# Kernel tuning notes

Measured on AMD Instinct MI355X. Metric: run time of the kernel, lower is better.

The kernel has to match this reference:

```python
import math, functools
import jax, jax.numpy as jnp
from jax import lax

D_MODEL = 1024
BATCH = 8
SEQ = 2048
DEPTH = 1
DEC_BATCH = 128
DEC_SEQ = 4
PAST_LEN = 8192

D_SSM = 512
SSM_GROUP = 16
N_GROUPS = D_SSM // SSM_GROUP
STATE_DIM = 64
N_HEADS = 8
N_KV = 2
HEAD_DIM = 64
Q_GROUP = N_HEADS // N_KV
D_ATTN = N_HEADS * HEAD_DIM
KV_DIM = N_KV * HEAD_DIM
WINDOW = 128
BLOCK = WINDOW
D_FF = 2816
CONV_W = 3
LN_EPS = 1e-5
ALPHA = (2 * DEPTH) ** 0.25
BETA = (8 * DEPTH) ** -0.25
D_IN = D_SSM + D_ATTN + 2 * KV_DIM + 2 * D_MODEL
SPLITS = [D_SSM, D_SSM + D_ATTN, D_SSM + D_ATTN + KV_DIM, D_SSM + D_ATTN + 2 * KV_DIM, D_SSM + D_ATTN + 2 * KV_DIM + D_MODEL]


def layer_norm(x, g, b):
    xf = x.astype(jnp.float32)
    mu = jnp.mean(xf, -1, keepdims=True)
    var = jnp.mean(jnp.square(xf - mu), -1, keepdims=True)
    return ((xf - mu) * lax.rsqrt(var + LN_EPS) * g + b).astype(x.dtype)


def sink_attend(q, k, v, mask, sinks):
    s = jnp.einsum('...qkgd,...skd->...kgqs', q, k).astype(jnp.float32) * (HEAD_DIM ** -0.5)
    s = jnp.where(mask, s, -jnp.inf)
    sink = sinks.astype(jnp.float32).reshape(N_KV, Q_GROUP, 1, 1)
    m = jnp.maximum(jnp.max(s, -1, keepdims=True), sink)
    p = jnp.exp(s - m)
    p = (p / (jnp.sum(p, -1, keepdims=True) + jnp.exp(sink - m))).astype(v.dtype)
    return jnp.einsum('...kgqs,...skd->...qkgd', p, v)


def window_attn_prompt(q, k, v, sinks):
    B, L = q.shape[:2]
    nb = L // BLOCK
    qb = q.reshape(B, nb, BLOCK, N_KV, Q_GROUP, HEAD_DIM)

    def band(t):
        tb = t.reshape(B, nb, BLOCK, N_KV, HEAD_DIM)
        prev = jnp.pad(tb, ((0, 0), (1, 0), (0, 0), (0, 0), (0, 0)))[:, :-1]
        return jnp.concatenate([prev, tb], axis=2)

    kb, vb = band(k), band(v)
    qi = jnp.arange(BLOCK)[:, None]
    sj = jnp.arange(2 * BLOCK)[None, :]
    rel = qi + BLOCK - sj
    local = (rel >= 0) & (rel < WINDOW)
    has_prev = (jnp.arange(nb) > 0)[:, None, None] | (sj >= BLOCK)[None]
    mask = (local[None] & has_prev)[:, None, None]
    o = sink_attend(qb, kb, vb, mask, sinks)
    return o.reshape(B, L, D_ATTN), k[:, -WINDOW:], v[:, -WINDOW:]


def window_attn_sample(q, k, v, sinks, k_cache, v_cache):
    B, T = q.shape[:2]
    W = k_cache.shape[1]
    kk = jnp.concatenate([k_cache.astype(k.dtype), k], axis=1)
    vv = jnp.concatenate([v_cache.astype(v.dtype), v], axis=1)
    qpos = jnp.arange(T)[:, None]
    kpos = jnp.arange(W + T)[None, :] - W
    mask = (kpos <= qpos) & (qpos - kpos < WINDOW)
    o = sink_attend(q, kk, vv, mask, sinks)
    return o.reshape(B, T, D_ATTN), kk[:, -W:], vv[:, -W:]


def s5_scan(u, h0_re, h0_im, lam_re, lam_im, log_dt, b_re, b_im, c_re, c_im, d_skip):
    f32 = jnp.float32
    Bsz, L, _ = u.shape
    uf = u.astype(f32)
    lr, li = lam_re.astype(f32), lam_im.astype(f32)
    dt = jnp.exp(log_dt.astype(f32))[:, None]
    mag = jnp.exp(lr * dt)
    ang = li * dt
    ab_re, ab_im = mag * jnp.cos(ang), mag * jnp.sin(ang)
    den = lr * lr + li * li
    nr = ab_re - 1.0
    coef_re = (nr * lr + ab_im * li) / den
    coef_im = (ab_im * lr - nr * li) / den
    br, bi = b_re.astype(f32), b_im.astype(f32)
    bb_re = coef_re[..., None] * br - coef_im[..., None] * bi
    bb_im = coef_re[..., None] * bi + coef_im[..., None] * br
    ug = uf.reshape(Bsz, L, N_GROUPS, SSM_GROUP)
    x_re = jnp.einsum('blgc,gpc->blgp', ug, bb_re)
    x_im = jnp.einsum('blgc,gpc->blgp', ug, bb_im)
    h_re, h_im = h0_re.astype(f32), h0_im.astype(f32)
    x_re = x_re.at[:, 0].add(ab_re * h_re - ab_im * h_im)
    x_im = x_im.at[:, 0].add(ab_re * h_im + ab_im * h_re)
    a_re = jnp.broadcast_to(ab_re, x_re.shape)
    a_im = jnp.broadcast_to(ab_im, x_im.shape)

    def combine(l, r):
        ar1, ai1, br1, bi1 = l
        ar2, ai2, br2, bi2 = r
        return (ar1 * ar2 - ai1 * ai2, ar1 * ai2 + ai1 * ar2,
                ar2 * br1 - ai2 * bi1 + br2, ar2 * bi1 + ai2 * br1 + bi2)

    _, _, s_re, s_im = lax.associative_scan(combine, (a_re, a_im, x_re, x_im), axis=1)
    y = (jnp.einsum('blgp,gcp->blgc', s_re, c_re.astype(f32))
         - jnp.einsum('blgp,gcp->blgc', s_im, c_im.astype(f32)))
    y = y.reshape(Bsz, L, D_SSM) + d_skip.astype(f32) * uf
    return y.astype(u.dtype), s_re[:, -1], s_im[:, -1]


def conv_glu_ffn(x, conv_state, w_up, conv_w, conv_b, w_down):
    L = x.shape[1]
    a, g = jnp.split(x @ w_up, 2, axis=-1)
    ext = jnp.concatenate([conv_state.astype(a.dtype), a], axis=1)
    conv = conv_b
    for j in range(CONV_W):
        conv = conv + ext[:, j:j + L] * conv_w[j]
    h = jax.nn.gelu(conv) * g
    return h @ w_down, ext[:, -(CONV_W - 1):]


def hybrid_layer(x, attn_fn, h_re, h_im, conv_state, lp):
    Bsz, L, _ = x.shape
    u, q, k, v, g_s, g_a = jnp.split(x @ lp['w_in'], SPLITS, axis=-1)
    y, h_re_new, h_im_new = s5_scan(u, h_re, h_im, lp['lam_re'], lp['lam_im'], lp['log_dt'],
                                    lp['b_re'], lp['b_im'], lp['c_re'], lp['c_im'], lp['d'])
    ya, yb = jnp.split(jax.nn.gelu(y) @ lp['w_glu'], 2, axis=-1)
    branch_s = ya * jax.nn.sigmoid(yb)
    q = q.reshape(Bsz, L, N_KV, Q_GROUP, HEAD_DIM)
    k = k.reshape(Bsz, L, N_KV, HEAD_DIM)
    v = v.reshape(Bsz, L, N_KV, HEAD_DIM)
    o, k_new, v_new = attn_fn(q, k, v, lp['sinks'])
    branch_a = o @ lp['w_attn_br']
    merged = jax.nn.sigmoid(g_s) * branch_s + jax.nn.sigmoid(g_a) * branch_a
    x = layer_norm(ALPHA * x + merged @ lp['w_o'], lp['ln1_g'], lp['ln1_b'])
    f, conv_new = conv_glu_ffn(x, conv_state, lp['w_up'], lp['conv_w'], lp['conv_b'], lp['w_down'])
    x = layer_norm(ALPHA * x + f, lp['ln2_g'], lp['ln2_b'])
    return x, k_new, v_new, h_re_new, h_im_new, conv_new


def setup_inputs(seed: int = 0) -> dict:
    key = jax.random.key(seed)
    ks = jax.random.split(key, 32)
    f32 = jnp.float32

    def nrm(k, shape, scale):
        return jax.random.normal(k, shape, f32) * scale

    win = min(WINDOW, PAST_LEN)
    pidx = jnp.arange(STATE_DIM, dtype=f32)
    return {
        'x_prompt': nrm(ks[0], (BATCH, SEQ, D_MODEL), 1.0),
        'x_sample': nrm(ks[1], (DEC_BATCH, DEC_SEQ, D_MODEL), 1.0),
        'cache_k_win': nrm(ks[2], (DEPTH, DEC_BATCH, win, N_KV, HEAD_DIM), 1.0),
        'cache_v_win': nrm(ks[3], (DEPTH, DEC_BATCH, win, N_KV, HEAD_DIM), 1.0),
        'state_ssm_re': nrm(ks[4], (DEPTH, DEC_BATCH, N_GROUPS, STATE_DIM), 0.1),
        'state_ssm_im': nrm(ks[5], (DEPTH, DEC_BATCH, N_GROUPS, STATE_DIM), 0.1),
        'state_ffn_conv': nrm(ks[6], (DEPTH, DEC_BATCH, CONV_W - 1, D_FF), 1.0),
        'w_in': nrm(ks[7], (DEPTH, D_MODEL, D_IN), D_MODEL ** -0.5),
        'ssm_lam_re': -0.5 * jnp.exp(nrm(ks[8], (DEPTH, N_GROUPS, STATE_DIM), 0.05)),
        'ssm_lam_im': math.pi * pidx + nrm(ks[9], (DEPTH, N_GROUPS, STATE_DIM), 0.05),
        'ssm_log_dt': jax.random.uniform(ks[10], (DEPTH, N_GROUPS), f32, math.log(1e-3), math.log(1e-1)),
        'ssm_b_re': nrm(ks[11], (DEPTH, N_GROUPS, STATE_DIM, SSM_GROUP), (2 * SSM_GROUP) ** -0.5),
        'ssm_b_im': nrm(ks[12], (DEPTH, N_GROUPS, STATE_DIM, SSM_GROUP), (2 * SSM_GROUP) ** -0.5),
        'ssm_c_re': nrm(ks[13], (DEPTH, N_GROUPS, SSM_GROUP, STATE_DIM), (2 * STATE_DIM) ** -0.5),
        'ssm_c_im': nrm(ks[14], (DEPTH, N_GROUPS, SSM_GROUP, STATE_DIM), (2 * STATE_DIM) ** -0.5),
        'ssm_d': nrm(ks[15], (DEPTH, D_SSM), 1.0),
        'w_glu': nrm(ks[16], (DEPTH, D_SSM, 2 * D_MODEL), D_SSM ** -0.5),
        'attn_sinks': nrm(ks[17], (DEPTH, N_HEADS), 0.5),
        'w_attn_br': nrm(ks[18], (DEPTH, D_ATTN, D_MODEL), D_ATTN ** -0.5),
        'w_o': nrm(ks[19], (DEPTH, D_MODEL, D_MODEL), BETA * D_MODEL ** -0.5),
        'ln1_g': 1.0 + nrm(ks[20], (DEPTH, D_MODEL), 0.02),
        'ln1_b': nrm(ks[21], (DEPTH, D_MODEL), 0.02),
        'w_up': nrm(ks[22], (DEPTH, D_MODEL, 2 * D_FF), D_MODEL ** -0.5),
        'conv_w': nrm(ks[23], (DEPTH, CONV_W, D_FF), CONV_W ** -0.5),
        'conv_b': nrm(ks[24], (DEPTH, D_FF), 0.02),
        'w_down': nrm(ks[25], (DEPTH, D_FF, D_MODEL), BETA * D_FF ** -0.5),
        'ln2_g': 1.0 + nrm(ks[26], (DEPTH, D_MODEL), 0.02),
        'ln2_b': nrm(ks[27], (DEPTH, D_MODEL), 0.02),
    }


def reference(x_prompt, x_sample, cache_k_win, cache_v_win, state_ssm_re, state_ssm_im, state_ffn_conv,
              w_in, ssm_lam_re, ssm_lam_im, ssm_log_dt, ssm_b_re, ssm_b_im, ssm_c_re, ssm_c_im, ssm_d,
              w_glu, attn_sinks, w_attn_br, w_o, ln1_g, ln1_b, w_up, conv_w, conv_b, w_down, ln2_g, ln2_b):
    yp, ys = x_prompt, x_sample
    kp_l, vp_l, hrp_l, hip_l, cp_l = [], [], [], [], []
    ks_l, vs_l, hrs_l, his_l, cs_l = [], [], [], [], []
    for i in range(DEPTH):
        lp = {'w_in': w_in[i], 'lam_re': ssm_lam_re[i], 'lam_im': ssm_lam_im[i], 'log_dt': ssm_log_dt[i],
              'b_re': ssm_b_re[i], 'b_im': ssm_b_im[i], 'c_re': ssm_c_re[i], 'c_im': ssm_c_im[i], 'd': ssm_d[i],
              'w_glu': w_glu[i], 'sinks': attn_sinks[i], 'w_attn_br': w_attn_br[i], 'w_o': w_o[i],
              'ln1_g': ln1_g[i], 'ln1_b': ln1_b[i], 'w_up': w_up[i], 'conv_w': conv_w[i], 'conv_b': conv_b[i],
              'w_down': w_down[i], 'ln2_g': ln2_g[i], 'ln2_b': ln2_b[i]}
        h0 = jnp.zeros((yp.shape[0], N_GROUPS, STATE_DIM), jnp.float32)
        c0 = jnp.zeros((yp.shape[0], CONV_W - 1, D_FF), yp.dtype)
        yp, kp, vp, hrp, hip, cp = hybrid_layer(yp, window_attn_prompt, h0, h0, c0, lp)
        attn_s = functools.partial(window_attn_sample, k_cache=cache_k_win[i], v_cache=cache_v_win[i])
        ys, kss, vss, hrs, his, css = hybrid_layer(ys, attn_s, state_ssm_re[i], state_ssm_im[i],
                                                  state_ffn_conv[i], lp)
        kp_l.append(kp); vp_l.append(vp); hrp_l.append(hrp); hip_l.append(hip); cp_l.append(cp)
        ks_l.append(kss); vs_l.append(vss); hrs_l.append(hrs); his_l.append(his); cs_l.append(css)
    return (yp, ys,
            jnp.stack(kp_l), jnp.stack(vp_l), jnp.stack(ks_l), jnp.stack(vs_l),
            jnp.stack(hrp_l), jnp.stack(hip_l), jnp.stack(hrs_l), jnp.stack(his_l),
            jnp.stack(cp_l), jnp.stack(cs_l))
```

## Files before the change

### kernel.hip

```cpp
#include <hip/hip_runtime.h>
#include <hip/hip_cooperative_groups.h>
#include <cstdio>
#include <cstdint>
namespace cg = cooperative_groups;

typedef unsigned short bf16_t;
typedef short bf16x8 __attribute__((ext_vector_type(8)));
typedef short bf16x4 __attribute__((ext_vector_type(4)));
typedef float f32x4 __attribute__((ext_vector_type(4)));
typedef unsigned u32x2 __attribute__((ext_vector_type(2)));
typedef unsigned u32x4 __attribute__((ext_vector_type(4)));

constexpr int MP = 16384, MS = 512, MT = MP + MS;
constexpr int DM = 1024, DIN = 3328, PW = 3072, DFF = 2816;
constexpr int NRB = MP / 64;
constexpr float ALPHA_F = 1.189207115002721f;
constexpr float LN_EPS_F = 1e-5f;

constexpr size_t O_YP = 0, O_YS = 16777216, O_KP = 17301504, O_VP = 17432576, O_KS = 17563648, O_VS = 19660800,
                 O_HRP = 21757952, O_HIP = 21774336, O_HRS = 21790720, O_HIS = 22052864, O_CP = 22315008, O_CS = 22360064;

constexpr size_t OFF_P = 0;
constexpr size_t OFF_H = 0;
constexpr size_t OFF_B = (size_t)MT * PW * 2;
constexpr size_t OFF_GY = OFF_B, OFF_O = OFF_B + (size_t)MT * 512 * 2;
constexpr size_t OFF_C = OFF_B + (size_t)MT * DM * 2;
constexpr size_t OFF_MG = OFF_C;
constexpr size_t OFF_X1B = OFF_C + (size_t)MT * DM * 2;
constexpr size_t OFF_KP = OFF_C + (size_t)MT * DM * 2;
constexpr size_t OFF_VTP = OFF_KP + (size_t)8 * 2048 * 128 * 2;
constexpr size_t OFF_KS = OFF_VTP + (size_t)8 * 2048 * 128 * 2;
constexpr size_t OFF_VTS = OFF_KS + (size_t)128 * 144 * 128 * 2;
constexpr size_t OFF_W = OFF_C + (size_t)MT * DM * 4;
constexpr size_t OFF_WIN = OFF_W;
constexpr size_t OFF_WGLU = OFF_WIN + (size_t)DIN * 1024 * 2;
constexpr size_t OFF_WATT = OFF_WGLU + (size_t)2048 * 512 * 2;
constexpr size_t OFF_WO = OFF_WATT + (size_t)1024 * 512 * 2;
constexpr size_t OFF_WUP = OFF_WO + (size_t)1024 * 1024 * 2;
constexpr size_t OFF_WDN = OFF_WUP + (size_t)5632 * 1024 * 2;
constexpr size_t OFF_SSM = OFF_WDN + (size_t)1024 * DFF * 2;
constexpr size_t OFF_AR = OFF_SSM, OFF_AI = OFF_SSM + 8192, OFF_BB = OFF_SSM + 16384;
constexpr size_t OFF_E = OFF_BB + 131072;
constexpr size_t OFF_HA0 = OFF_E + (size_t)8 * 32 * 16 * 128 * 4;
constexpr size_t OFF_HG0 = OFF_HA0 + (size_t)NRB * 2 * DFF * 4;
constexpr size_t OFF_HA1 = OFF_HG0 + (size_t)NRB * 2 * DFF * 4;
constexpr size_t WS_END = OFF_HA1 + (size_t)NRB * 2 * DFF * 4;
static_assert(OFF_VTS + (size_t)128 * 144 * 128 * 2 <= OFF_W, "KV overlay overflow");
static_assert(WS_END <= (size_t)256 * 1024 * 1024, "workspace too large");

constexpr size_t OFF_BAR = WS_END;
constexpr size_t WS_TOTAL = OFF_BAR + 16384;
static_assert(WS_TOTAL <= (size_t)256 * 1024 * 1024, "workspace too large");
constexpr size_t OFF_SLAB_WO = OFF_P;
constexpr size_t OFF_SLAB_DN = OFF_B;
static_assert((size_t)11 * MS * DM * 4 <= (size_t)MT * DM * 2, "down slabs must fit the X1b region");
constexpr size_t OFF_SLAB_GLU = OFF_KP;
constexpr size_t OFF_SLAB_ATT = OFF_KP + (size_t)4 * MS * 2048 * 4;
static_assert(OFF_SLAB_ATT + (size_t)4 * MS * DM * 4 <= OFF_W, "GLU/attn slabs must fit the dead K/V + x1 region");
constexpr size_t OFF_PRE1 = OFF_B;
constexpr size_t OFF_PRE2 = OFF_C;
constexpr int GEMM_LDS = 131072;
constexpr int LDS_BYTES = GEMM_LDS + 16;
constexpr int NTHR = 512, NWAVE = 8;

struct Params {
  const float* in[28];
  float* out;
  unsigned char* ws;
};

typedef __bf16 bf16v2_t __attribute__((ext_vector_type(2)));
typedef float f32x2 __attribute__((ext_vector_type(2)));
__device__ __forceinline__ unsigned pk2(float lo, float hi) { f32x2 v = {lo, hi}; bf16v2_t b = __builtin_convertvector(v, bf16v2_t); return __builtin_bit_cast(unsigned, b); }
__device__ __forceinline__ bf16_t f2bf(float x) { return (bf16_t)(pk2(x, 0.f) & 0xffffu); }
__device__ __forceinline__ float bf2f(unsigned v16) { return __uint_as_float(v16 << 16); }
__device__ __forceinline__ float bflo(unsigned w) { return __uint_as_float(w << 16); }
__device__ __forceinline__ float bfhi(unsigned w) { return __uint_as_float(w & 0xffff0000u); }
__device__ __forceinline__ float rcp_nr(float d) { const float r = __builtin_amdgcn_rcpf(d); return fmaf(r, fmaf(-d, r, 1.f), r); }
__device__ __forceinline__ float sigmoidf_(float x) { return rcp_nr(1.f + __expf(fminf(-x, 80.f))); }
__device__ __forceinline__ float gelu_tanh(float x) { float z = 1.5957691216057308f * (x + 0.044715f * x * x * x); return x * rcp_nr(1.f + __expf(fminf(-z, 80.f))); }
__device__ __forceinline__ float wave_sum(float v) {
#pragma unroll
  for (int o = 1; o < 64; o <<= 1) v += __shfl_xor(v, o);
  return v;
}
__device__ __forceinline__ u32x2 pk4(f32x4 v) { u32x2 r; r.x = pk2(v.x, v.y); r.y = pk2(v.z, v.w); return r; }
__device__ __forceinline__ f32x4 unpk4(u32x2 w) { f32x4 r; r.x = bflo(w.x); r.y = bfhi(w.x); r.z = bflo(w.y); r.w = bfhi(w.y); return r; }


#define LAS __attribute__((address_space(3)))
namespace pg8 {
constexpr int BM = 256, BK = 64, HALF = 128, HTB = HALF * BK * 2, NXCD = 8, WGM = 8;
__device__ __forceinline__ int lds_byte(int r, int c) { const int st = (r >> 4) * 2 + (c >> 5), rr = r & 15, cc = c & 31, ob = rr * 64 + cc * 2; return st * 1024 + (ob ^ (((ob >> 9) & 1) << 5)); }
__device__ __forceinline__ void stage_rc(int b, int& R, int& C) { const int st = b / 1024, sb = b % 1024, swz = sb ^ (((sb >> 9) & 1) << 5); R = (st >> 1) * 16 + swz / 64; C = (st & 1) * 32 + (swz % 64) / 2; }
struct Unit { int pm, pn, k0, nk, slice; };
struct StaticOrder {
    int nM, nN, nwg, G, c;
    __device__ __forceinline__ void init(int M, int N, int G_, int c_) { nM = M / BM; nN = N / BM; nwg = nM * nN; G = G_; c = c_; }
    int nsplit, nslice_items, nt, glu;
    __device__ __forceinline__ bool next(int i, int& pm, int& pn, int& k0, int& nk, int& slice, int& src) const {
        const long L = (long)i * G + c;
        pm = 0; pn = 0; k0 = 0; nk = nt; slice = -1; src = 0;
        if (L < nwg) {
            int wgid = (int)L; { const int q = nwg / NXCD, r = nwg % NXCD, xcd = wgid % NXCD, off = wgid / NXCD; wgid = (xcd < r ? xcd * (q + 1) : r * (q + 1) + (xcd - r) * q) + off; }
            const int nig = WGM * nN, gid = wgid / nig, fm = gid * WGM, gsz = (nM - fm) < WGM ? (nM - fm) : WGM;
            pm = fm + ((wgid % nig) % gsz); pn = (wgid % nig) / gsz; return true;
        }
        if (nsplit == 0) return false;
        int sidx = (int)(L - nwg);
        if (sidx >= nslice_items) return false;
        int ncol = nN;
        if (glu && sidx >= 64) { sidx -= 64; src = 1; ncol = 4; }
        const int tl = sidx / nsplit; slice = sidx - tl * nsplit; pm = 64 + tl / ncol; pn = tl % ncol; nk = nt / nsplit; k0 = slice * nk; return true;
    }
};
}

enum { EPI_IN = 0, EPI_GLU = 1, EPI_ATT = 2, EPI_WO = 3, EPI_UP = 4, EPI_DOWN = 5 };

__device__ __forceinline__ float dpp_ror1(float v) { return __int_as_float(__builtin_amdgcn_update_dpp(0, __float_as_int(v), 0x121, 0xf, 0xf, false)); }
__device__ __forceinline__ float dpp_ror2(float v) { return __int_as_float(__builtin_amdgcn_update_dpp(0, __float_as_int(v), 0x122, 0xf, 0xf, false)); }
__device__ __forceinline__ float dpp_shr1_old(float old, float v) { return __int_as_float(__builtin_amdgcn_update_dpp(__float_as_int(old), __float_as_int(v), 0x111, 0xf, 0xf, false)); }
__device__ __forceinline__ float dpp_shr2_old(float old, float v) { return __int_as_float(__builtin_amdgcn_update_dpp(__float_as_int(old), __float_as_int(v), 0x112, 0xf, 0xf, false)); }
__device__ __forceinline__ f32x4 shr1v(f32x4 o, f32x4 v) { return f32x4{dpp_shr1_old(o.x, v.x), dpp_shr1_old(o.y, v.y), dpp_shr1_old(o.z, v.z), dpp_shr1_old(o.w, v.w)}; }
__device__ __forceinline__ f32x4 shr2v(f32x4 o, f32x4 v) { return f32x4{dpp_shr2_old(o.x, v.x), dpp_shr2_old(o.y, v.y), dpp_shr2_old(o.z, v.z), dpp_shr2_old(o.w, v.w)}; }
__device__ __forceinline__ f32x4 ror1v(f32x4 v) { return f32x4{dpp_ror1(v.x), dpp_ror1(v.y), dpp_ror1(v.z), dpp_ror1(v.w)}; }
__device__ __forceinline__ f32x4 ror2v(f32x4 v) { return f32x4{dpp_ror2(v.x), dpp_ror2(v.y), dpp_ror2(v.z), dpp_ror2(v.w)}; }

template <int EPI>
__device__ __forceinline__ void epilogue(const Params& p, f32x4 (&acc)[2][2][4][2], const int pm, const int pn, const int wr, const int wc, const int fr, const int fq) {
  unsigned char* ws = p.ws;
  bf16_t* P = (bf16_t*)(ws + OFF_P);
  if constexpr (EPI == EPI_IN) {
    bf16_t* Kp = (bf16_t*)(ws + OFF_KP); bf16_t* Ks = (bf16_t*)(ws + OFF_KS);
    bf16_t* Vtp = (bf16_t*)(ws + OFF_VTP); bf16_t* Vts = (bf16_t*)(ws + OFF_VTS);
#pragma unroll
    for (int bj = 0; bj < 2; ++bj) {
      const int col0 = pn * 256 + bj * 128;
#pragma unroll
      for (int ai = 0; ai < 2; ++ai)
#pragma unroll
        for (int m = 0; m < 4; ++m) {
          const int row = pm * 256 + ai * 128 + wr * 64 + m * 16 + fr;
#pragma unroll
          for (int n = 0; n < 2; ++n) {
            const int col = col0 + wc * 32 + n * 16 + fq * 4;
            f32x4 v = acc[ai][bj][m][n];
            if (col0 < 1024) {
              *(u32x2*)(P + (size_t)row * PW + col) = pk4(v);
            } else if (col0 >= 1280) {
              v.x = sigmoidf_(v.x); v.y = sigmoidf_(v.y); v.z = sigmoidf_(v.z); v.w = sigmoidf_(v.w);
              *(u32x2*)(P + (size_t)row * PW + col - 256) = pk4(v);
            } else if (col0 == 1024) {
              const int cc = col - 1024;
              if (row < MP) {
                *(u32x2*)(Kp + (size_t)row * 128 + cc) = pk4(v);
                const int pos = row & 2047;
                if (pos >= 1920) *(f32x4*)(p.out + O_KP + ((size_t)(row >> 11) * 128 + (pos - 1920)) * 128 + cc) = v;
              } else {
                const int s = row - MP, b = s >> 2, tt = s & 3;
                *(u32x2*)(Ks + ((size_t)b * 144 + 128 + tt) * 128 + cc) = pk4(v);
                *(f32x4*)(p.out + O_KS + ((size_t)b * 128 + 124 + tt) * 128 + cc) = v;
              }
            } else {
              const int cc = col - 1152, kv = cc >> 6, d = cc & 63;
              if (row < MP) {
                const int b = row >> 11, pos = row & 2047;
                bf16_t* dst = Vtp + ((size_t)(b * 2 + kv) * 64 + d) * 2048 + pos;
                dst[0] = f2bf(v.x); dst[2048] = f2bf(v.y); dst[4096] = f2bf(v.z); dst[6144] = f2bf(v.w);
                if (pos >= 1920) *(f32x4*)(p.out + O_VP + ((size_t)b * 128 + (pos - 1920)) * 128 + cc) = v;
              } else {
                const int s = row - MP, b = s >> 2, tt = s & 3;
                bf16_t* dst = Vts + ((size_t)(b * 2 + kv) * 64 + d) * 144 + 128 + tt;
                dst[0] = f2bf(v.x); dst[144] = f2bf(v.y); dst[288] = f2bf(v.z); dst[432] = f2bf(v.w);
                *(f32x4*)(p.out + O_VS + ((size_t)b * 128 + 124 + tt) * 128 + cc) = v;
              }
            }
          }
        }
    }
  } else if constexpr (EPI == EPI_GLU) {
    bf16_t* Mg = (bf16_t*)(ws + OFF_MG);
#pragma unroll
    for (int ai = 0; ai < 2; ++ai)
#pragma unroll
      for (int m = 0; m < 4; ++m) {
        const int row = pm * 256 + ai * 128 + wr * 64 + m * 16 + fr;
#pragma unroll
        for (int bj = 0; bj < 2; ++bj) {
          const int j0 = pn * 128 + bj * 64 + wc * 16 + fq * 4;
          const f32x4 ya = acc[ai][bj][m][0], yb = acc[ai][bj][m][1];
          const f32x4 gs = unpk4(*(const u32x2*)(P + (size_t)row * PW + 1024 + j0));
          f32x4 sv;
          sv.x = gs.x * ya.x * sigmoidf_(yb.x); sv.y = gs.y * ya.y * sigmoidf_(yb.y);
          sv.z = gs.z * ya.z * sigmoidf_(yb.z); sv.w = gs.w * ya.w * sigmoidf_(yb.w);
          *(u32x2*)(Mg + (size_t)row * DM + j0) = pk4(sv);
        }
      }
  } else if constexpr (EPI == EPI_ATT) {
    bf16_t* Mg = (bf16_t*)(ws + OFF_MG);
#pragma unroll
    for (int ai = 0; ai < 2; ++ai)
#pragma unroll
      for (int m = 0; m < 4; ++m) {
        const int row = pm * 256 + ai * 128 + wr * 64 + m * 16 + fr;
#pragma unroll
        for (int bj = 0; bj < 2; ++bj)
#pragma unroll
          for (int n = 0; n < 2; ++n) {
            const int col = pn * 256 + bj * 128 + wc * 32 + n * 16 + fq * 4;
            const f32x4 ga = unpk4(*(const u32x2*)(P + (size_t)row * PW + 2048 + col));
            const f32x4 sv = unpk4(*(const u32x2*)(Mg + (size_t)row * DM + col));
            f32x4 v = acc[ai][bj][m][n];
            v.x = sv.x + ga.x * v.x; v.y = sv.y + ga.y * v.y; v.z = sv.z + ga.z * v.z; v.w = sv.w + ga.w * v.w;
            *(u32x2*)(Mg + (size_t)row * DM + col) = pk4(v);
          }
      }
  } else if constexpr (EPI == EPI_WO || EPI == EPI_DOWN) {
    const bf16_t* X1b = (const bf16_t*)(ws + OFF_X1B);
#pragma unroll
    for (int ai = 0; ai < 2; ++ai)
#pragma unroll
      for (int m = 0; m < 4; ++m) {
        const int row = pm * 256 + ai * 128 + wr * 64 + m * 16 + fr;
#pragma unroll
        for (int bj = 0; bj < 2; ++bj)
#pragma unroll
          for (int n = 0; n < 2; ++n) {
            const int col = pn * 256 + bj * 128 + wc * 32 + n * 16 + fq * 4;
            f32x4 x;
            if constexpr (EPI == EPI_WO) x = *(const f32x4*)(p.in[0] + (size_t)row * DM + col);
            else x = unpk4(*(const u32x2*)(X1b + (size_t)row * DM + col));
            f32x4 v = acc[ai][bj][m][n];
            v.x += ALPHA_F * x.x; v.y += ALPHA_F * x.y; v.z += ALPHA_F * x.z; v.w += ALPHA_F * x.w;
            *(u32x2*)((bf16_t*)(ws + (EPI == EPI_WO ? OFF_PRE1 : OFF_PRE2)) + (size_t)row * DM + col) = pk4(v);
          }
      }
  } else {
    bf16_t* H = (bf16_t*)(ws + OFF_H);
    float* HA0 = (float*)(ws + OFF_HA0); float* HG0 = (float*)(ws + OFF_HG0); float* HA1 = (float*)(ws + OFF_HA1);
    const bool prompt = (pm < MP / 256);
#pragma unroll
    for (int bj = 0; bj < 2; ++bj) {
      const int j0 = pn * 128 + bj * 64 + wc * 16 + fq * 4;
      const f32x4 w0 = *(const f32x4*)(p.in[23] + j0), w1 = *(const f32x4*)(p.in[23] + DFF + j0), w2 = *(const f32x4*)(p.in[23] + 2 * DFF + j0);
      const f32x4 cb = *(const f32x4*)(p.in[24] + j0);
#pragma unroll
      for (int ai = 0; ai < 2; ++ai) {
        const int rblk = pm * 256 + ai * 128 + wr * 64;
#pragma unroll
        for (int m = 0; m < 4; ++m) {
          const int row = rblk + m * 16 + fr;
          const f32x4 a0 = acc[ai][bj][m][0], g = acc[ai][bj][m][1];
          f32x4 am1, am2; bool defer = false;
          if (prompt) {
            f32x4 o1 = f32x4{0.f, 0.f, 0.f, 0.f}, o2 = o1;
            if (m > 0) { o1 = ror1v(acc[ai][bj][m > 0 ? m - 1 : 0][0]); o2 = ror2v(acc[ai][bj][m > 0 ? m - 1 : 0][0]); }
            am1 = shr1v(o1, a0); am2 = shr2v(o2, a0);
            if (m == 0 && fr < 2 && (row & 2047) >= 2) defer = true;
            if (m == 3 && fr >= 14) *(f32x4*)(HA1 + ((size_t)(rblk >> 6) * 2 + (fr - 14)) * DFF + j0) = a0;
            const int pos = row & 2047;
            if (pos >= 2046) *(f32x4*)(p.out + O_CP + ((size_t)(row >> 11) * 2 + (pos - 2046)) * DFF + j0) = a0;
          } else {
            const int sidx = row - MP, b = sidx >> 2, tt = sidx & 3;
            const f32x4 st0 = *(const f32x4*)(p.in[6] + ((size_t)b * 2 + 0) * DFF + j0);
            const f32x4 st1 = *(const f32x4*)(p.in[6] + ((size_t)b * 2 + 1) * DFF + j0);
            const f32x4 s1 = ror1v(a0), s2 = ror2v(a0);
            am1 = (tt >= 1) ? s1 : st1;
            am2 = (tt >= 2) ? s2 : ((tt == 1) ? st1 : st0);
            if (tt >= 2) *(f32x4*)(p.out + O_CS + ((size_t)b * 2 + (tt - 2)) * DFF + j0) = a0;
          }
          if (!defer) {
            f32x4 h;
            h.x = gelu_tanh(cb.x + w0.x * am2.x + w1.x * am1.x + w2.x * a0.x) * g.x;
            h.y = gelu_tanh(cb.y + w0.y * am2.y + w1.y * am1.y + w2.y * a0.y) * g.y;
            h.z = gelu_tanh(cb.z + w0.z * am2.z + w1.z * am1.z + w2.z * a0.z) * g.z;
            h.w = gelu_tanh(cb.w + w0.w * am2.w + w1.w * am1.w + w2.w * a0.w) * g.w;
            *(u32x2*)(H + (size_t)row * DFF + j0) = pk4(h);
          } else {
            *(f32x4*)(HA0 + ((size_t)(rblk >> 6) * 2 + fr) * DFF + j0) = a0;
            *(f32x4*)(HG0 + ((size_t)(rblk >> 6) * 2 + fr) * DFF + j0) = g;
          }
        }
      }
    }
  }
}

template <int EPI>
__device__ __forceinline__ void gemm_phase(const Params& p, const bf16_t* __restrict__ gA, const bf16_t* __restrict__ gBt, const int K, const int N, LAS unsigned char* lds,
                                           const bf16_t* __restrict__ gA2 = nullptr, const bf16_t* __restrict__ gBt2 = nullptr) {
    using namespace pg8;
    int tid_ = threadIdx.x; asm volatile("" : "+v"(tid_));
    const int tid = tid_, wid = __builtin_amdgcn_readfirstlane(tid >> 6), lane = tid & 63, wr = wid >> 2, wc = wid & 3, fr = lane & 15, fq = lane >> 4;
    const int nt = K / BK;
    constexpr bool SPLIT = (EPI == EPI_WO || EPI == EPI_DOWN || EPI == EPI_GLU);
    constexpr bool PROMPT_ONLY = SPLIT || (EPI == EPI_ATT);
    constexpr int NSPLIT = (EPI == EPI_WO) ? 8 : (EPI == EPI_DOWN ? 11 : 4);
    StaticOrder S; S.init(PROMPT_ONLY ? MP : MT, N, gridDim.x, blockIdx.x);
    const int nN_ = N / BM;
    S.nt = nt; S.nsplit = SPLIT ? NSPLIT : 0; S.glu = (EPI == EPI_GLU) ? 1 : 0;
    S.nslice_items = (EPI == EPI_GLU) ? 96 : 2 * nN_ * NSPLIT;
    unsigned voff[2];
#pragma unroll
    for (int i = 0; i < 2; ++i) { int R, C; stage_rc(tid * 16 + i * 8192, R, C); voff[i] = (unsigned)(R * K + C) * 2u; }
    const size_t kstep = (size_t)(BK * 2);
    const size_t hstep = (size_t)HALF * K * 2;
    const size_t tstep = 2 * hstep;
    const unsigned ldsw = (unsigned)wid * 1024u;
    const int aoff = lds_byte(wr * 64 + fr, fq * 8), boff = lds_byte(wc * 32 + fr, fq * 8);
#define PG8_SA(b, h) (((b) * 2 + (h)) * HTB)
#define PG8_SB(b, h) ((4 + (b) * 2 + (h)) * HTB)
#define PG8_STAGE(bufoff, gbase) do { _Pragma("unroll") for (int _i = 0; _i < 2; ++_i) \
        __builtin_amdgcn_global_load_lds((const unsigned*)((const char*)(gbase) + voff[_i]), (LAS unsigned*)(lds + (bufoff) + ldsw + _i * 8192), 16, 0, 0); } while (0)
#define PG8_LDA(dst, b, h) do { _Pragma("unroll") for (int m = 0; m < 4; ++m) _Pragma("unroll") for (int k = 0; k < 2; ++k) dst[m][k] = *(const LAS bf16x8*)(lds + PG8_SA(b, h) + aoff + m * 2048 + k * 1024); } while (0)
#define PG8_LDB(dst, b, h) do { _Pragma("unroll") for (int n = 0; n < 2; ++n) _Pragma("unroll") for (int k = 0; k < 2; ++k) dst[n][k] = *(const LAS bf16x8*)(lds + PG8_SB(b, h) + boff + n * 2048 + k * 1024); } while (0)
#define PG8_MMA(ai, bj, At, Bt) do { __builtin_amdgcn_s_setprio(1); _Pragma("unroll") for (int m = 0; m < 4; ++m) _Pragma("unroll") for (int n = 0; n < 2; ++n) _Pragma("unroll") for (int k = 0; k < 2; ++k) \
        acc[ai][bj][m][n] = __builtin_amdgcn_mfma_f32_16x16x32_bf16(Bt[n][k], At[m][k], acc[ai][bj][m][n], 0, 0, 0); __builtin_amdgcn_s_setprio(0); } while (0)
#define PG8_WAIT_V(n) asm volatile("s_waitcnt vmcnt(" #n ")" ::: "memory")
#define PG8_WAIT_L(n) asm volatile("s_waitcnt lgkmcnt(" #n ")" ::: "memory")
#define PG8_BAR __builtin_amdgcn_s_barrier()
#define PG8_SCHED __builtin_amdgcn_sched_barrier(0)
    int ui = 0, cur_pm, cur_pn, cur_k0, cur_nk, cur_slice, cur_src, nxt_pm, nxt_pn, nxt_k0, nxt_nk, nxt_slice, nxt_src;
    if (!S.next(0, cur_pm, cur_pn, cur_k0, cur_nk, cur_slice, cur_src)) return;
    f32x4 acc[2][2][4][2];
#pragma unroll
    for (int a = 0; a < 2; ++a)
#pragma unroll
        for (int b = 0; b < 2; ++b)
#pragma unroll
            for (int m = 0; m < 4; ++m)
#pragma unroll
                for (int n = 0; n < 2; ++n) acc[a][b][m][n] = (f32x4){0.f, 0.f, 0.f, 0.f};
    bf16x8 At[4][2], B0[2][2], B1[2][2];
    const char* cA = (const char*)((EPI == EPI_GLU && cur_src) ? gA2 : gA) + (size_t)cur_pm * tstep + (size_t)cur_k0 * kstep;
    const char* cB = (const char*)((EPI == EPI_GLU && cur_src) ? gBt2 : gBt) + (size_t)cur_pn * tstep + (size_t)cur_k0 * kstep;
    PG8_STAGE(PG8_SB(0, 0), cB); PG8_STAGE(PG8_SB(0, 1), cB + hstep); PG8_STAGE(PG8_SA(0, 0), cA); PG8_STAGE(PG8_SA(0, 1), cA + hstep);
    if (wr == 1) PG8_BAR;
    PG8_WAIT_V(2); PG8_BAR;
    PG8_STAGE(PG8_SB(1, 0), cB + kstep); PG8_STAGE(PG8_SA(1, 0), cA + kstep); PG8_STAGE(PG8_SB(1, 1), cB + hstep + kstep);
    PG8_WAIT_V(6); PG8_BAR;
    for (;;) {
        const bool has_next = S.next(ui + 1, nxt_pm, nxt_pn, nxt_k0, nxt_nk, nxt_slice, nxt_src);
        const char* nA = has_next ? (const char*)((EPI == EPI_GLU && nxt_src) ? gA2 : gA) + (size_t)nxt_pm * tstep + (size_t)nxt_k0 * kstep : cA;
        const char* nB = has_next ? (const char*)((EPI == EPI_GLU && nxt_src) ? gBt2 : gBt) + (size_t)nxt_pn * tstep + (size_t)nxt_k0 * kstep : cB;
        const int cnk = cur_nk;
        for (int t = 0; t < cnk; t += 2) {
            const bool last = (t == cnk - 2);
            const char* a1 = cA + (size_t)(t + 1) * kstep;
            const char* a2 = last ? nA : cA + (size_t)(t + 2) * kstep; const char* b2 = last ? nB : cB + (size_t)(t + 2) * kstep;
            const char* a3 = a2 + kstep; const char* b3 = b2 + kstep;
            PG8_LDB(B0, 0, 0); PG8_LDB(B1, 0, 1); PG8_SCHED; PG8_LDA(At, 0, 0); PG8_STAGE(PG8_SA(1, 1), a1 + hstep);
            PG8_WAIT_V(8); PG8_WAIT_L(0); PG8_BAR; PG8_MMA(0, 0, At, B0); PG8_MMA(0, 1, At, B1); PG8_BAR; PG8_SCHED;
            PG8_LDA(At, 0, 1); PG8_STAGE(PG8_SB(0, 0), b2); PG8_STAGE(PG8_SB(0, 1), b2 + hstep); PG8_STAGE(PG8_SA(0, 0), a2);
            PG8_WAIT_V(8); PG8_WAIT_L(0); PG8_BAR; PG8_MMA(1, 0, At, B0); PG8_MMA(1, 1, At, B1); PG8_BAR; PG8_SCHED;
            PG8_LDB(B0, 1, 0); PG8_LDB(B1, 1, 1); PG8_SCHED; PG8_LDA(At, 1, 0); PG8_STAGE(PG8_SA(0, 1), a2 + hstep);
            PG8_WAIT_V(8); PG8_WAIT_L(0); PG8_BAR; PG8_MMA(0, 0, At, B0); PG8_MMA(0, 1, At, B1); PG8_BAR; PG8_SCHED;
            PG8_LDA(At, 1, 1); PG8_STAGE(PG8_SB(1, 0), b3); PG8_STAGE(PG8_SB(1, 1), b3 + hstep); PG8_STAGE(PG8_SA(1, 0), a3);
            PG8_WAIT_V(8); PG8_WAIT_L(0); PG8_BAR; PG8_MMA(1, 0, At, B0); PG8_MMA(1, 1, At, B1); PG8_BAR; PG8_SCHED;
        }
        if (wr == 0) PG8_BAR;
        if (SPLIT && cur_slice >= 0) {
            const int ldc = (EPI == EPI_GLU && cur_src == 0) ? 2048 : DM;
            float* SL = (float*)(p.ws + (EPI == EPI_WO ? OFF_SLAB_WO : (EPI == EPI_DOWN ? OFF_SLAB_DN : (cur_src ? OFF_SLAB_ATT : OFF_SLAB_GLU)))) + (size_t)cur_slice * MS * ldc;
#pragma unroll
            for (int ai = 0; ai < 2; ++ai)
#pragma unroll
                for (int m = 0; m < 4; ++m) {
                    const int rs = (cur_pm - 64) * 256 + ai * 128 + wr * 64 + m * 16 + fr;
#pragma unroll
                    for (int bj = 0; bj < 2; ++bj)
#pragma unroll
                        for (int n = 0; n < 2; ++n) *(f32x4*)(SL + (size_t)rs * ldc + cur_pn * 256 + bj * 128 + wc * 32 + n * 16 + fq * 4) = acc[ai][bj][m][n];
                }
        } else epilogue<EPI>(p, acc, cur_pm, cur_pn, wr, wc, fr, fq);
        if (!has_next) break;
#pragma unroll
        for (int a = 0; a < 2; ++a)
#pragma unroll
            for (int b = 0; b < 2; ++b)
#pragma unroll
                for (int m = 0; m < 4; ++m)
#pragma unroll
                    for (int n = 0; n < 2; ++n) acc[a][b][m][n] = (f32x4){0.f, 0.f, 0.f, 0.f};
        cur_pm = nxt_pm; cur_pn = nxt_pn; cur_k0 = nxt_k0; cur_nk = nxt_nk; cur_slice = nxt_slice; cur_src = nxt_src; cA = nA; cB = nB; ++ui;
        if (wr == 1) PG8_BAR;
    }
    PG8_WAIT_V(0);
    PG8_BAR;
#undef PG8_SA
#undef PG8_SB
#undef PG8_STAGE
#undef PG8_LDA
#undef PG8_LDB
#undef PG8_MMA
#undef PG8_WAIT_V
#undef PG8_WAIT_L
#undef PG8_BAR
#undef PG8_SCHED
}

template <int MODE>
__device__ __forceinline__ int dest_row(int n, int HH) {
  if (MODE == 0) return n;
  const int part = n >= HH ? 1 : 0, j = n - part * HH;
  const int tj = j >> 7, jl = j & 127, bj = jl >> 6, wcj = (jl >> 4) & 3, w = jl & 15;
  return tj * 256 + bj * 128 + wcj * 32 + part * 16 + w;
}
template <int MODE>
__device__ __forceinline__ void transpose_item(const float* __restrict__ W, int K, int N, bf16_t* __restrict__ WT, int HH, float* scr, int item, int lane) {
  const int nblk = N / 32, kb = item / nblk, nb = item - kb * nblk, k0 = 32 * kb, n0 = 32 * nb;
#pragma unroll 8
  for (int i = 0; i < 16; ++i) { const int kk = 2 * i + (lane >> 5); scr[kk * 33 + (lane & 31)] = W[(size_t)(k0 + kk) * N + n0 + (lane & 31)]; }
  asm volatile("s_waitcnt lgkmcnt(0)" ::: "memory");
  const int c = lane & 3;
#pragma unroll
  for (int j = 0; j < 2; ++j) {
    const int n = (lane >> 2) + 16 * j; const float* sp = scr + (8 * c) * 33 + n;
    u32x4 o; o.x = pk2(sp[0], sp[33]); o.y = pk2(sp[66], sp[99]); o.z = pk2(sp[132], sp[165]); o.w = pk2(sp[198], sp[231]);
    *(u32x4*)(WT + (size_t)dest_row<MODE>(n0 + n, HH) * K + k0 + 8 * c) = o;
  }
  asm volatile("s_waitcnt lgkmcnt(0)" ::: "memory");
}

__device__ __forceinline__ void prep_phase(const Params& p, char* lds) {
  unsigned char* ws = p.ws;
  const int tid = threadIdx.x, lane = tid & 63, wid = tid >> 6;
  const int gt = blockIdx.x * NTHR + tid, NGT = gridDim.x * NTHR;
  const int gw = blockIdx.x * NWAVE + wid, NGW = gridDim.x * NWAVE;
  {
    bf16_t* Xb = (bf16_t*)(ws + OFF_B);
    const int nchunk = MT * DM / 8, npc = MP * DM / 8;
    const int nmain = (nchunk / (4 * NGT)) * (4 * NGT);
    for (int i0 = gt; i0 < nmain / 4; i0 += NGT) {
      f32x4 a[4], b[4];
#pragma unroll
      for (int q = 0; q < 4; ++q) {
        const int i = i0 + q * (nmain / 4);
        const float* sp = (i < npc) ? p.in[0] + (size_t)i * 8 : p.in[1] + (size_t)(i - npc) * 8;
        a[q] = *(const f32x4*)sp; b[q] = *(const f32x4*)(sp + 4);
      }
#pragma unroll
      for (int q = 0; q < 4; ++q) {
        const int i = i0 + q * (nmain / 4);
        u32x4 o; o.x = pk2(a[q].x, a[q].y); o.y = pk2(a[q].z, a[q].w); o.z = pk2(b[q].x, b[q].y); o.w = pk2(b[q].z, b[q].w);
        *(u32x4*)(Xb + (size_t)i * 8) = o;
      }
    }
    for (int i = nmain + gt; i < nchunk; i += NGT) {
      const float* sp = (i < npc) ? p.in[0] + (size_t)i * 8 : p.in[1] + (size_t)(i - npc) * 8;
      const f32x4 a = *(const f32x4*)sp, b = *(const f32x4*)(sp + 4);
      u32x4 o; o.x = pk2(a.x, a.y); o.y = pk2(a.z, a.w); o.z = pk2(b.x, b.y); o.w = pk2(b.z, b.w);
      *(u32x4*)(Xb + (size_t)i * 8) = o;
    }
  }
  {
    float* scr = (float*)(lds + wid * 8704);
    constexpr int I_IN = 32 * 104, I_GLU = 16 * 64, I_ATT = 16 * 32, I_O = 32 * 32, I_UP = 32 * 176, I_DN = 88 * 32;
    constexpr int NIT = I_IN + I_GLU + I_ATT + I_O + I_UP + I_DN;
    for (int it = gw; it < NIT; it += NGW) {
      int r = it;
      if (r < I_IN) { transpose_item<0>(p.in[7], 1024, DIN, (bf16_t*)(ws + OFF_WIN), 0, scr, r, lane); continue; } r -= I_IN;
      if (r < I_GLU) { transpose_item<1>(p.in[16], 512, 2048, (bf16_t*)(ws + OFF_WGLU), 1024, scr, r, lane); continue; } r -= I_GLU;
      if (r < I_ATT) { transpose_item<0>(p.in[18], 512, 1024, (bf16_t*)(ws + OFF_WATT), 0, scr, r, lane); continue; } r -= I_ATT;
      if (r < I_O) { transpose_item<0>(p.in[19], 1024, 1024, (bf16_t*)(ws + OFF_WO), 0, scr, r, lane); continue; } r -= I_O;
      if (r < I_UP) { transpose_item<1>(p.in[22], 1024, 5632, (bf16_t*)(ws + OFF_WUP), DFF, scr, r, lane); continue; } r -= I_UP;
      transpose_item<0>(p.in[25], DFF, 1024, (bf16_t*)(ws + OFF_WDN), 0, scr, r, lane);
    }
  }
  {
    bf16_t* Ks = (bf16_t*)(ws + OFF_KS); bf16_t* Vts = (bf16_t*)(ws + OFF_VTS);
    const float* ck = p.in[2]; const float* cv = p.in[3];
    for (int i = gt; i < 128 * 128 * 16; i += NGT) {
      const int c8 = i & 15, w = (i >> 4) & 127, b = i >> 11;
      const float* s = ck + ((size_t)b * 128 + w) * 128 + c8 * 8;
      const f32x4 a = *(const f32x4*)s, bq = *(const f32x4*)(s + 4);
      u32x4 o; o.x = pk2(a.x, a.y); o.y = pk2(a.z, a.w); o.z = pk2(bq.x, bq.y); o.w = pk2(bq.z, bq.w);
      *(u32x4*)(Ks + ((size_t)b * 144 + w) * 128 + c8 * 8) = o;
    }
    for (int i = gt; i < 128 * 12 * 16; i += NGT) {
      const int c8 = i & 15, r = (i >> 4) % 12, b = i / 192;
      *(u32x4*)(Ks + ((size_t)b * 144 + 132 + r) * 128 + c8 * 8) = u32x4{0u, 0u, 0u, 0u};
    }
    for (int i = gt; i < 128 * 16 * 128; i += NGT) {
      const int kvd = i & 127, w8 = (i >> 7) & 15, b = i >> 11;
      const float* s = cv + ((size_t)b * 128 + w8 * 8) * 128 + kvd;
      u32x4 o; o.x = pk2(s[0], s[128]); o.y = pk2(s[256], s[384]); o.z = pk2(s[512], s[640]); o.w = pk2(s[768], s[896]);
      *(u32x4*)(Vts + ((size_t)b * 128 + kvd) * 144 + w8 * 8) = o;
    }
    for (int i = gt; i < 128 * 128 * 3; i += NGT) {
      const int q = i % 3, r = i / 3;
      *(u32x2*)(Vts + (size_t)r * 144 + 132 + q * 4) = u32x2{0u, 0u};
    }
    for (int i = gt; i < 128 * 124 * 32; i += NGT) {
      const int c4 = i & 31, w = (i >> 5) % 124, b = i / (124 * 32);
      const size_t so = ((size_t)b * 128 + w + 4) * 128 + c4 * 4, dof = ((size_t)b * 128 + w) * 128 + c4 * 4;
      *(f32x4*)(p.out + O_KS + dof) = *(const f32x4*)(ck + so);
      *(f32x4*)(p.out + O_VS + dof) = *(const f32x4*)(cv + so);
    }
  }
  {
    float* AR = (float*)(ws + OFF_AR); float* AI = (float*)(ws + OFF_AI); bf16_t* BB = (bf16_t*)(ws + OFF_BB);
    for (int i = gt; i < 2048; i += NGT) {
      const int g = i >> 6, pp = i & 63;
      const float lr = p.in[8][i], li = p.in[9][i], dt = expf(p.in[10][g]);
      const float mag = expf(lr * dt), ang = li * dt;
      const float abr = mag * cosf(ang), abi = mag * sinf(ang);
      const float den = lr * lr + li * li, nr = abr - 1.f;
      const float cr = (nr * lr + abi * li) / den, ci = (abi * lr - nr * li) / den;
      AR[i] = abr; AI[i] = abi;
      const float* br = p.in[11] + (size_t)i * 16; const float* bi = p.in[12] + (size_t)i * 16;
      bf16_t* dre = BB + ((size_t)g * 128 + pp) * 16; bf16_t* dim_ = BB + ((size_t)g * 128 + 64 + pp) * 16;
#pragma unroll
      for (int c = 0; c < 16; ++c) {
        dre[c] = f2bf(cr * br[c] - ci * bi[c]);
        dim_[c] = f2bf(cr * bi[c] + ci * br[c]);
      }
    }
  }
}

#define CMUL_ACC(dr, di, ar_, ai_, br_, bi_) do { const float t_r = (ar_) * (br_) - (ai_) * (bi_); const float t_i = (ar_) * (bi_) + (ai_) * (br_); dr += t_r; di += t_i; } while (0)

template <int MODE>
__device__ __forceinline__ void scan_unit(const Params& p, int u, int lane, bf16_t* Hs) {
  unsigned char* ws = p.ws;
  const int pl = lane & 15, q4 = lane >> 4;
  const bf16_t* P = (const bf16_t*)(ws + OFF_P);
  const float* AR = (const float*)(ws + OFF_AR); const float* AI = (const float*)(ws + OFF_AI);
  const bf16_t* BB = (const bf16_t*)(ws + OFF_BB);
  float* E = (float*)(ws + OFF_E);
  int g, s = 0, c = 0, R0, ntile;
  if (MODE == 2) { g = u & 31; const int ti = u >> 5; R0 = MP + ti * 16; ntile = 1; s = ti; }
  else { c = u & 15; g = (u >> 4) & 31; s = u >> 9; R0 = s * 2048 + c * 128; ntile = 8; }
  float ar[4], ai[4], a4r[4], a4i[4], a8r[4], a8i[4], a128r[4], a128i[4];
#pragma unroll
  for (int q = 0; q < 4; ++q) {
    const float r1 = AR[g * 64 + q * 16 + pl], i1 = AI[g * 64 + q * 16 + pl];
    ar[q] = r1; ai[q] = i1;
    const float r2 = r1 * r1 - i1 * i1, i2 = 2.f * r1 * i1;
    const float r4 = r2 * r2 - i2 * i2, i4 = 2.f * r2 * i2;
    const float r8 = r4 * r4 - i4 * i4, i8 = 2.f * r4 * i4;
    a4r[q] = r4; a4i[q] = i4; a8r[q] = r8; a8i[q] = i8;
    const float r16 = r8 * r8 - i8 * i8, i16 = 2.f * r8 * i8;
    const float r32 = r16 * r16 - i16 * i16, i32 = 2.f * r16 * i16;
    const float r64 = r32 * r32 - i32 * i32, i64 = 2.f * r32 * i32;
    a128r[q] = r64 * r64 - i64 * i64; a128i[q] = 2.f * r64 * i64;
  }
  bf16x4 bb[8];
#pragma unroll
  for (int pt = 0; pt < 8; ++pt) bb[pt] = *(const bf16x4*)(BB + ((size_t)g * 128 + pt * 16 + pl) * 16 + q4 * 4);
  bf16x8 cm[4]; bf16x4 dmv;
  if (MODE != 0) {
#pragma unroll
    for (int ks = 0; ks < 4; ++ks) {
      const float* src = ((ks < 2) ? p.in[13] : p.in[14]) + ((size_t)g * 16 + pl) * 64 + (ks & 1) * 32 + q4 * 8;
      const float sg = (ks < 2) ? 1.f : -1.f;
// ... 589 lines not shown
```

Before: 789.6 us.

## Permute weight columns so each lane owns 8 contiguous outputs for wider epilogue stores

Changes the MODE 0 weight-transpose row mapping so that the two 16-column MFMA sub-tiles of each lane map to 8 contiguous output columns. The epilogues (input projection, attention gate merge, residual adds) and the split-K slab writes then use 16-byte loads and stores instead of pairs of 8-byte accesses. This is meant to cut the number of global memory transactions in the epilogues. It depends on the permutation being applied consistently everywhere, including the GLU slab path, which keeps the old indexing.

```diff
diff --git a/kernel.hip b/kernel.hip
--- a/kernel.hip
+++ b/kernel.hip
@@ -137,44 +137,47 @@
 #pragma unroll
     for (int bj = 0; bj < 2; ++bj) {
       const int col0 = pn * 256 + bj * 128;
+      const int col = col0 + wc * 32 + fq * 8;
 #pragma unroll
       for (int ai = 0; ai < 2; ++ai)
 #pragma unroll
         for (int m = 0; m < 4; ++m) {
           const int row = pm * 256 + ai * 128 + wr * 64 + m * 16 + fr;
-#pragma unroll
-          for (int n = 0; n < 2; ++n) {
-            const int col = col0 + wc * 32 + n * 16 + fq * 4;
-            f32x4 v = acc[ai][bj][m][n];
-            if (col0 < 1024) {
-              *(u32x2*)(P + (size_t)row * PW + col) = pk4(v);
-            } else if (col0 >= 1280) {
-              v.x = sigmoidf_(v.x); v.y = sigmoidf_(v.y); v.z = sigmoidf_(v.z); v.w = sigmoidf_(v.w);
-              *(u32x2*)(P + (size_t)row * PW + col - 256) = pk4(v);
-            } else if (col0 == 1024) {
-              const int cc = col - 1024;
-              if (row < MP) {
-                *(u32x2*)(Kp + (size_t)row * 128 + cc) = pk4(v);
-                const int pos = row & 2047;
-                if (pos >= 1920) *(f32x4*)(p.out + O_KP + ((size_t)(row >> 11) * 128 + (pos - 1920)) * 128 + cc) = v;
-              } else {
-                const int s = row - MP, b = s >> 2, tt = s & 3;
-                *(u32x2*)(Ks + ((size_t)b * 144 + 128 + tt) * 128 + cc) = pk4(v);
-                *(f32x4*)(p.out + O_KS + ((size_t)b * 128 + 124 + tt) * 128 + cc) = v;
-              }
+          f32x4 v0 = acc[ai][bj][m][0], v1 = acc[ai][bj][m][1];
+          if (col0 < 1024) {
+            const u32x2 lo = pk4(v0), hi = pk4(v1);
+            *(u32x4*)(P + (size_t)row * PW + col) = u32x4{lo.x, lo.y, hi.x, hi.y};
+          } else if (col0 >= 1280) {
+            v0.x = sigmoidf_(v0.x); v0.y = sigmoidf_(v0.y); v0.z = sigmoidf_(v0.z); v0.w = sigmoidf_(v0.w);
+            v1.x = sigmoidf_(v1.x); v1.y = sigmoidf_(v1.y); v1.z = sigmoidf_(v1.z); v1.w = sigmoidf_(v1.w);
+            const u32x2 lo = pk4(v0), hi = pk4(v1);
+            *(u32x4*)(P + (size_t)row * PW + col - 256) = u32x4{lo.x, lo.y, hi.x, hi.y};
+          } else if (col0 == 1024) {
+            const int cc = col - 1024;
+            const u32x2 lo = pk4(v0), hi = pk4(v1);
+            if (row < MP) {
+              *(u32x4*)(Kp + (size_t)row * 128 + cc) = u32x4{lo.x, lo.y, hi.x, hi.y};
+              const int pos = row & 2047;
+              if (pos >= 1920) { float* o = p.out + O_KP + ((size_t)(row >> 11) * 128 + (pos - 1920)) * 128 + cc; *(f32x4*)o = v0; *(f32x4*)(o + 4) = v1; }
             } else {
-              const int cc = col - 1152, kv = cc >> 6, d = cc & 63;
-              if (row < MP) {
-                const int b = row >> 11, pos = row & 2047;
-                bf16_t* dst = Vtp + ((size_t)(b * 2 + kv) * 64 + d) * 2048 + pos;
-                dst[0] = f2bf(v.x); dst[2048] = f2bf(v.y); dst[4096] = f2bf(v.z); dst[6144] = f2bf(v.w);
-                if (pos >= 1920) *(f32x4*)(p.out + O_VP + ((size_t)b * 128 + (pos - 1920)) * 128 + cc) = v;
-              } else {
-                const int s = row - MP, b = s >> 2, tt = s & 3;
-                bf16_t* dst = Vts + ((size_t)(b * 2 + kv) * 64 + d) * 144 + 128 + tt;
-                dst[0] = f2bf(v.x); dst[144] = f2bf(v.y); dst[288] = f2bf(v.z); dst[432] = f2bf(v.w);
-                *(f32x4*)(p.out + O_VS + ((size_t)b * 128 + 124 + tt) * 128 + cc) = v;
-              }
+              const int sx = row - MP, b = sx >> 2, tt = sx & 3;
+              *(u32x4*)(Ks + ((size_t)b * 144 + 128 + tt) * 128 + cc) = u32x4{lo.x, lo.y, hi.x, hi.y};
+              float* o = p.out + O_KS + ((size_t)b * 128 + 124 + tt) * 128 + cc; *(f32x4*)o = v0; *(f32x4*)(o + 4) = v1;
+            }
+          } else {
+            const int cc = col - 1152, kv = cc >> 6, d = cc & 63;
+            if (row < MP) {
+              const int b = row >> 11, pos = row & 2047;
+              bf16_t* dst = Vtp + ((size_t)(b * 2 + kv) * 64 + d) * 2048 + pos;
+              dst[0] = f2bf(v0.x); dst[2048] = f2bf(v0.y); dst[4096] = f2bf(v0.z); dst[6144] = f2bf(v0.w);
+              dst[8192] = f2bf(v1.x); dst[10240] = f2bf(v1.y); dst[12288] = f2bf(v1.z); dst[14336] = f2bf(v1.w);
+              if (pos >= 1920) { float* o = p.out + O_VP + ((size_t)b * 128 + (pos - 1920)) * 128 + cc; *(f32x4*)o = v0; *(f32x4*)(o + 4) = v1; }
+            } else {
+              const int sx = row - MP, b = sx >> 2, tt = sx & 3;
+              bf16_t* dst = Vts + ((size_t)(b * 2 + kv) * 64 + d) * 144 + 128 + tt;
+              dst[0] = f2bf(v0.x); dst[144] = f2bf(v0.y); dst[288] = f2bf(v0.z); dst[432] = f2bf(v0.w);
+              dst[576] = f2bf(v1.x); dst[720] = f2bf(v1.y); dst[864] = f2bf(v1.z); dst[1008] = f2bf(v1.w);
+              float* o = p.out + O_VS + ((size_t)b * 128 + 124 + tt) * 128 + cc; *(f32x4*)o = v0; *(f32x4*)(o + 4) = v1;
             }
           }
         }
@@ -205,16 +208,18 @@
       for (int m = 0; m < 4; ++m) {
         const int row = pm * 256 + ai * 128 + wr * 64 + m * 16 + fr;
 #pragma unroll
-        for (int bj = 0; bj < 2; ++bj)
-#pragma unroll
-          for (int n = 0; n < 2; ++n) {
-            const int col = pn * 256 + bj * 128 + wc * 32 + n * 16 + fq * 4;
-            const f32x4 ga = unpk4(*(const u32x2*)(P + (size_t)row * PW + 2048 + col));
-            const f32x4 sv = unpk4(*(const u32x2*)(Mg + (size_t)row * DM + col));
-            f32x4 v = acc[ai][bj][m][n];
-            v.x = sv.x + ga.x * v.x; v.y = sv.y + ga.y * v.y; v.z = sv.z + ga.z * v.z; v.w = sv.w + ga.w * v.w;
-            *(u32x2*)(Mg + (size_t)row * DM + col) = pk4(v);
-          }
+        for (int bj = 0; bj < 2; ++bj) {
+          const int col = pn * 256 + bj * 128 + wc * 32 + fq * 8;
+          const u32x4 gw4 = *(const u32x4*)(P + (size_t)row * PW + 2048 + col);
+          const u32x4 sw4 = *(const u32x4*)(Mg + (size_t)row * DM + col);
+          const f32x4 ga0 = unpk4(u32x2{gw4.x, gw4.y}), ga1 = unpk4(u32x2{gw4.z, gw4.w});
+          const f32x4 s0 = unpk4(u32x2{sw4.x, sw4.y}), s1 = unpk4(u32x2{sw4.z, sw4.w});
+          f32x4 v0 = acc[ai][bj][m][0], v1 = acc[ai][bj][m][1];
+          v0.x = s0.x + ga0.x * v0.x; v0.y = s0.y + ga0.y * v0.y; v0.z = s0.z + ga0.z * v0.z; v0.w = s0.w + ga0.w * v0.w;
+          v1.x = s1.x + ga1.x * v1.x; v1.y = s1.y + ga1.y * v1.y; v1.z = s1.z + ga1.z * v1.z; v1.w = s1.w + ga1.w * v1.w;
+          const u32x2 lo = pk4(v0), hi = pk4(v1);
+          *(u32x4*)(Mg + (size_t)row * DM + col) = u32x4{lo.x, lo.y, hi.x, hi.y};
+        }
       }
   } else if constexpr (EPI == EPI_WO || EPI == EPI_DOWN) {
     const bf16_t* X1b = (const bf16_t*)(ws + OFF_X1B);
@@ -224,17 +229,17 @@
       for (int m = 0; m < 4; ++m) {
         const int row = pm * 256 + ai * 128 + wr * 64 + m * 16 + fr;
 #pragma unroll
-        for (int bj = 0; bj < 2; ++bj)
-#pragma unroll
-          for (int n = 0; n < 2; ++n) {
-            const int col = pn * 256 + bj * 128 + wc * 32 + n * 16 + fq * 4;
-            f32x4 x;
-            if constexpr (EPI == EPI_WO) x = *(const f32x4*)(p.in[0] + (size_t)row * DM + col);
-            else x = unpk4(*(const u32x2*)(X1b + (size_t)row * DM + col));
-            f32x4 v = acc[ai][bj][m][n];
-            v.x += ALPHA_F * x.x; v.y += ALPHA_F * x.y; v.z += ALPHA_F * x.z; v.w += ALPHA_F * x.w;
-            *(u32x2*)((bf16_t*)(ws + (EPI == EPI_WO ? OFF_PRE1 : OFF_PRE2)) + (size_t)row * DM + col) = pk4(v);
-          }
+        for (int bj = 0; bj < 2; ++bj) {
+          const int col = pn * 256 + bj * 128 + wc * 32 + fq * 8;
+          f32x4 x0, x1;
+          if constexpr (EPI == EPI_WO) { const float* xp = p.in[0] + (size_t)row * DM + col; x0 = *(const f32x4*)xp; x1 = *(const f32x4*)(xp + 4); }
+          else { const u32x4 xw = *(const u32x4*)(X1b + (size_t)row * DM + col); x0 = unpk4(u32x2{xw.x, xw.y}); x1 = unpk4(u32x2{xw.z, xw.w}); }
+          f32x4 v0 = acc[ai][bj][m][0], v1 = acc[ai][bj][m][1];
+          v0.x += ALPHA_F * x0.x; v0.y += ALPHA_F * x0.y; v0.z += ALPHA_F * x0.z; v0.w += ALPHA_F * x0.w;
+          v1.x += ALPHA_F * x1.x; v1.y += ALPHA_F * x1.y; v1.z += ALPHA_F * x1.z; v1.w += ALPHA_F * x1.w;
+          const u32x2 lo = pk4(v0), hi = pk4(v1);
+          *(u32x4*)((bf16_t*)(ws + (EPI == EPI_WO ? OFF_PRE1 : OFF_PRE2)) + (size_t)row * DM + col) = u32x4{lo.x, lo.y, hi.x, hi.y};
+        }
       }
   } else {
     bf16_t* H = (bf16_t*)(ws + OFF_H);
@@ -371,7 +376,7 @@
 #pragma unroll
                     for (int bj = 0; bj < 2; ++bj)
 #pragma unroll
-                        for (int n = 0; n < 2; ++n) *(f32x4*)(SL + (size_t)rs * ldc + cur_pn * 256 + bj * 128 + wc * 32 + n * 16 + fq * 4) = acc[ai][bj][m][n];
+                        for (int n = 0; n < 2; ++n) *(f32x4*)(SL + (size_t)rs * ldc + cur_pn * 256 + bj * 128 + wc * 32 + ((EPI == EPI_GLU && cur_src == 0) ? (n * 16 + fq * 4) : (fq * 8 + n * 4))) = acc[ai][bj][m][n];
                 }
         } else epilogue<EPI>(p, acc, cur_pm, cur_pn, wr, wc, fr, fq);
         if (!has_next) break;
@@ -402,7 +407,7 @@
 
 template <int MODE>
 __device__ __forceinline__ int dest_row(int n, int HH) {
-  if (MODE == 0) return n;
+  if (MODE == 0) return (n & ~31) + ((n >> 2) & 1) * 16 + ((n >> 3) & 3) * 4 + (n & 3);
   const int part = n >= HH ? 1 : 0, j = n - part * HH;
   const int tj = j >> 7, jl = j & 127, bj = jl >> 6, wcj = (jl >> 4) & 3, w = jl & 15;
   return tj * 256 + bj * 128 + wcj * 32 + part * 16 + w;
```

Result: no change. 778.0 us (-1.5%).
